# Optimization experiments

Measured on AMD Instinct MI355X. Metric: run time of the kernel, lower is better.

## Reference

```python
"""Hybrid parallel-head-group backbone block for a latent diffusion / flow-matching generator.

Four layers of one trunk. Each layer is a single mixer sub-layer: adaLN-modulated
pre-RMSNorm, ONE combined input projection whose columns are partitioned among three
head groups (A: differential attention with 2-D axial rotary, B: grouped-query attention
with 2-D axial rotary, C: 2-D neighbourhood attention with a learned relative-position
bias), each group widened with a SiLU gate path; the gated group outputs are
concatenated into ONE output projection and added to the residual through the adaLN gate.
Context tokens are an un-noised prefix sharing all layer weights, modulated by c_ctx,
reading only context tokens; latent queries attend in one softmax to their latent keys
plus all context keys.

Inputs : x (BATCH, SEQ, D_MODEL), c (BATCH, D_MODEL), ctx (BATCH, CTX_LEN, D_MODEL),
         c_ctx (D_MODEL,), per-layer stacked parameters (leading axis DEPTH).
Output : latent stream (BATCH, SEQ, D_MODEL).
"""
import math
import jax
import jax.numpy as jnp
from jax import lax
import numpy as np

D_MODEL = 1024
BATCH = 8
SEQ = 2048
DEPTH = 4

CTX_LEN = 256
GRID_W = 64
HEAD_DIM = 64
MIX_W = D_MODEL
A_HEADS = D_MODEL // (4 * HEAD_DIM)
A_DK = HEAD_DIM // 2
A_DV = HEAD_DIM
A_W = A_HEADS * HEAD_DIM
B_HEADS = 3 * D_MODEL // (8 * HEAD_DIM)
B_KV_HEADS = 2
B_W = B_HEADS * HEAD_DIM
B_KV_W = B_KV_HEADS * HEAD_DIM
C_HEADS = 3 * D_MODEL // (8 * HEAD_DIM)
C_W = C_HEADS * HEAD_DIM
WIN_H = 8
WIN_W = 16
Q_BLOCK = 128
ROPE_THETA = 10000.0
EPS = 1e-6
SPLIT_SIZES = (A_W, A_W, A_W, A_W, B_W, B_KV_W, B_KV_W, B_W, C_W, C_W, C_W, C_W)
IN_W = sum(SPLIT_SIZES)


def rms_norm(x, g):
    xf = x.astype(jnp.float32)
    y = xf * lax.rsqrt(jnp.mean(xf * xf, axis=-1, keepdims=True) + EPS)
    return (y * g.astype(jnp.float32)).astype(x.dtype)


def axial_rope(x, row, col):
    d = x.shape[-1]
    nf = d // 4
    inv = ROPE_THETA ** (-jnp.arange(nf, dtype=jnp.float32) / nf)
    ang = jnp.concatenate([row[:, None] * inv, col[:, None] * inv], axis=-1)
    shape = (1, x.shape[1]) + (1,) * (x.ndim - 3) + (d // 2,)
    cos = jnp.cos(ang).reshape(shape)
    sin = jnp.sin(ang).reshape(shape)
    xf = x.astype(jnp.float32)
    x1, x2 = xf[..., : d // 2], xf[..., d // 2:]
    return jnp.concatenate([x1 * cos - x2 * sin, x2 * cos + x1 * sin], axis=-1).astype(x.dtype)


def map_query_blocks(fn, q):
    b, s = q.shape[:2]
    nb = s // Q_BLOCK
    qb = jnp.moveaxis(q.reshape((b, nb, Q_BLOCK) + q.shape[2:]), 1, 0)
    out = lax.map(fn, qb)
    return jnp.moveaxis(out, 0, 1).reshape((b, s) + out.shape[3:])


def diff_attend(q, k, v, lam):
    s = jnp.einsum('bqhmd,bkhmd->bhmqk', q, k).astype(jnp.float32) * (q.shape[-1] ** -0.5)
    p = jax.nn.softmax(s, axis=-1)
    a = (p[:, :, 0] - lam * p[:, :, 1]).astype(v.dtype)
    return jnp.einsum('bhqk,bkhd->bqhd', a, v)


def gqa_attend(q, k, v):
    b, nq, h, d = q.shape
    kvh = k.shape[2]
    qg = q.reshape(b, nq, kvh, h // kvh, d)
    s = jnp.einsum('bqhgd,bkhd->bhgqk', qg, k).astype(jnp.float32) * (d ** -0.5)
    p = jax.nn.softmax(s, axis=-1).astype(v.dtype)
    o = jnp.einsum('bhgqk,bkhd->bqhgd', p, v)
    return o.reshape(b, nq, h * v.shape[-1])


def neighbourhood_attend(q, k, v, k_ctx, v_ctx, rpb, rows):
    b, s, h, d = q.shape
    kh = min(WIN_H, rows)
    kw = WIN_W
    scale = d ** -0.5
    qg = q.reshape(b, rows, GRID_W, h, d)
    kg = k.reshape(b, rows, GRID_W, h, d)
    vg = v.reshape(b, rows, GRID_W, h, d)
    r = jnp.arange(rows)
    cidx = jnp.arange(GRID_W)
    r0 = jnp.clip(r - kh // 2, 0, rows - kh)
    key_rows = r0[:, None] + jnp.arange(kh)
    k_blk = kg[:, key_rows]
    v_blk = vg[:, key_rows]
    c0 = jnp.clip(cidx - kw // 2, 0, GRID_W - kw)
    in_win = (cidx[None, :] >= c0[:, None]) & (cidx[None, :] < c0[:, None] + kw)
    dr = key_rows - r[:, None] + (WIN_H - 1)
    dc = jnp.clip(cidx[None, :] - cidx[:, None] + (WIN_W - 1), 0, 2 * WIN_W - 2)
    bias = rpb[:, dr[:, None, :, None], dc[None, :, None, :]]
    s_nb = jnp.einsum('brqhd,brkwhd->bhrqkw', qg, k_blk).astype(jnp.float32) * scale
    s_nb = s_nb + bias.astype(jnp.float32)[None]
    s_nb = jnp.where(in_win[:, None, :], s_nb, -jnp.inf)
    s_cx = jnp.einsum('brqhd,bchd->bhrqc', qg, k_ctx).astype(jnp.float32) * scale
    n_nb = kh * GRID_W
    sc = jnp.concatenate([s_nb.reshape(b, h, rows, GRID_W, n_nb), s_cx], axis=-1)
    p = jax.nn.softmax(sc, axis=-1).astype(v.dtype)
    p_nb = p[..., :n_nb].reshape(b, h, rows, GRID_W, kh, GRID_W)
    p_cx = p[..., n_nb:]
    o = jnp.einsum('bhrqkw,brkwhd->brqhd', p_nb, v_blk) + jnp.einsum('bhrqc,bchd->brqhd', p_cx, v_ctx)
    return o.reshape(b, s, h * d)


def split_proj(p):
    idx = np.cumsum(SPLIT_SIZES)[:-1].tolist()
    return jnp.split(p, idx, axis=-1)


def setup_inputs(seed: int = 0) -> dict:
    key = jax.random.key(seed)
    ks = jax.random.split(key, 22)
    nrm = jax.random.normal
    f32 = jnp.float32
    return {
        'x': nrm(ks[0], (BATCH, SEQ, D_MODEL), f32),
        'c': nrm(ks[1], (BATCH, D_MODEL), f32),
        'ctx': nrm(ks[2], (BATCH, CTX_LEN, D_MODEL), f32),
        'c_ctx': nrm(ks[3], (D_MODEL,), f32),
        'norm_g': 1.0 + 0.05 * nrm(ks[4], (DEPTH, D_MODEL), f32),
        'w_ada': nrm(ks[5], (DEPTH, D_MODEL, 3 * D_MODEL), f32) * (0.5 * D_MODEL ** -0.5),
        'b_ada': 0.01 * nrm(ks[6], (DEPTH, 3 * D_MODEL), f32),
        'w_in': nrm(ks[7], (DEPTH, D_MODEL, IN_W), f32) * (D_MODEL ** -0.5),
        'w_out': nrm(ks[8], (DEPTH, MIX_W, D_MODEL), f32) * (MIX_W ** -0.5),
        'diff_q_norm': 1.0 + 0.05 * nrm(ks[9], (DEPTH, A_DK), f32),
        'diff_k_norm': 1.0 + 0.05 * nrm(ks[10], (DEPTH, A_DK), f32),
        'lambda_q1': 0.1 * nrm(ks[11], (DEPTH, A_DK), f32),
        'lambda_k1': 0.1 * nrm(ks[12], (DEPTH, A_DK), f32),
        'lambda_q2': 0.1 * nrm(ks[13], (DEPTH, A_DK), f32),
        'lambda_k2': 0.1 * nrm(ks[14], (DEPTH, A_DK), f32),
        'diff_subln': 1.0 + 0.05 * nrm(ks[15], (DEPTH, A_DV), f32),
        'gqa_q_norm': 1.0 + 0.05 * nrm(ks[16], (DEPTH, HEAD_DIM), f32),
        'gqa_k_norm': 1.0 + 0.05 * nrm(ks[17], (DEPTH, HEAD_DIM), f32),
        'nat_q_norm': 1.0 + 0.05 * nrm(ks[18], (DEPTH, HEAD_DIM), f32),
        'nat_k_norm': 1.0 + 0.05 * nrm(ks[19], (DEPTH, HEAD_DIM), f32),
        'nat_rpb': 0.1 * nrm(ks[20], (DEPTH, C_HEADS, 2 * WIN_H - 1, 2 * WIN_W - 1), f32),
    }


def reference(x, c, ctx, c_ctx, norm_g, w_ada, b_ada, w_in, w_out, diff_q_norm, diff_k_norm,
              lambda_q1, lambda_k1, lambda_q2, lambda_k2, diff_subln, gqa_q_norm, gqa_k_norm,
              nat_q_norm, nat_k_norm, nat_rpb):
    b, s, _ = x.shape
    n_ctx = ctx.shape[1]
    rows = s // GRID_W
    t = jnp.arange(s)
    row = (t // GRID_W).astype(jnp.float32)
    col = (t % GRID_W).astype(jnp.float32)
    for l in range(DEPTH):
        lam_init = 0.8 - 0.6 * math.exp(-0.3 * l)
        sh, sc, gt = jnp.split(jax.nn.silu(c) @ w_ada[l] + b_ada[l], 3, axis=-1)
        sh_c, sc_c, gt_c = jnp.split(jax.nn.silu(c_ctx) @ w_ada[l] + b_ada[l], 3, axis=-1)
        h = rms_norm(x, norm_g[l]) * (1 + sc[:, None]) + sh[:, None]
        hc = rms_norm(ctx, norm_g[l]) * (1 + sc_c) + sh_c
        qa, ka, va, ga, qb, kb, vb, gb, qn, kn, vn, gn = split_proj(h @ w_in[l])
        qa_c, ka_c, va_c, ga_c, qb_c, kb_c, vb_c, gb_c, qn_c, kn_c, vn_c, gn_c = split_proj(hc @ w_in[l])

        lam = (jnp.exp(jnp.sum(lambda_q1[l] * lambda_k1[l])) - jnp.exp(jnp.sum(lambda_q2[l] * lambda_k2[l]))
               + lam_init).astype(jnp.float32)
        qa = axial_rope(rms_norm(qa.reshape(b, s, A_HEADS, 2, A_DK), diff_q_norm[l]), row, col)
        ka = axial_rope(rms_norm(ka.reshape(b, s, A_HEADS, 2, A_DK), diff_k_norm[l]), row, col)
        ka_c = rms_norm(ka_c.reshape(b, n_ctx, A_HEADS, 2, A_DK), diff_k_norm[l])
        va_c = va_c.reshape(b, n_ctx, A_HEADS, A_DV)
        ka_all = jnp.concatenate([ka, ka_c], axis=1)
        va_all = jnp.concatenate([va.reshape(b, s, A_HEADS, A_DV), va_c], axis=1)
        oa = map_query_blocks(lambda q_blk: diff_attend(q_blk, ka_all, va_all, lam), qa)
        ya = (rms_norm(oa, diff_subln[l]) * (1 - lam_init)).reshape(b, s, A_W) * jax.nn.silu(ga)

        qb = axial_rope(rms_norm(qb.reshape(b, s, B_HEADS, HEAD_DIM), gqa_q_norm[l]), row, col)
        kb = axial_rope(rms_norm(kb.reshape(b, s, B_KV_HEADS, HEAD_DIM), gqa_k_norm[l]), row, col)
        kb_c = rms_norm(kb_c.reshape(b, n_ctx, B_KV_HEADS, HEAD_DIM), gqa_k_norm[l])
        vb_c = vb_c.reshape(b, n_ctx, B_KV_HEADS, HEAD_DIM)
        kb_all = jnp.concatenate([kb, kb_c], axis=1)
        vb_all = jnp.concatenate([vb.reshape(b, s, B_KV_HEADS, HEAD_DIM), vb_c], axis=1)
        yb = map_query_blocks(lambda q_blk: gqa_attend(q_blk, kb_all, vb_all), qb) * jax.nn.silu(gb)

        qn = rms_norm(qn.reshape(b, s, C_HEADS, HEAD_DIM), nat_q_norm[l])
        kn = rms_norm(kn.reshape(b, s, C_HEADS, HEAD_DIM), nat_k_norm[l])
        kn_c = rms_norm(kn_c.reshape(b, n_ctx, C_HEADS, HEAD_DIM), nat_k_norm[l])
        vn_c = vn_c.reshape(b, n_ctx, C_HEADS, HEAD_DIM)
        yn = neighbourhood_attend(qn, kn, vn.reshape(b, s, C_HEADS, HEAD_DIM), kn_c, vn_c, nat_rpb[l], rows)
        yn = yn * jax.nn.silu(gn)

        y = jnp.concatenate([ya, yb, yn], axis=-1) @ w_out[l]

        if l < DEPTH - 1:
            qa_c = rms_norm(qa_c.reshape(b, n_ctx, A_HEADS, 2, A_DK), diff_q_norm[l])
            oa_c = diff_attend(qa_c, ka_c, va_c, lam)
            ya_c = (rms_norm(oa_c, diff_subln[l]) * (1 - lam_init)).reshape(b, n_ctx, A_W) * jax.nn.silu(ga_c)
            qb_c = rms_norm(qb_c.reshape(b, n_ctx, B_HEADS, HEAD_DIM), gqa_q_norm[l])
            yb_c = gqa_attend(qb_c, kb_c, vb_c) * jax.nn.silu(gb_c)
            qn_c = rms_norm(qn_c.reshape(b, n_ctx, C_HEADS, HEAD_DIM), nat_q_norm[l])
            yn_c = gqa_attend(qn_c, kn_c, vn_c) * jax.nn.silu(gn_c)
            ctx = ctx + gt_c * (jnp.concatenate([ya_c, yb_c, yn_c], axis=-1) @ w_out[l])

        x = x + gt[:, None] * y
    return x
```

## Files before the change

### kernel.hip

```cpp
#include <hip/hip_runtime.h>
#include <hip/hip_cooperative_groups.h>
#include <cstdio>
#include <cstdint>
namespace cg = cooperative_groups;

#ifndef DBL
#define DBL 0
#endif
#ifndef N_LAUNCH_MODE
#define N_LAUNCH_MODE 1
#endif

#define DI __device__ __forceinline__
typedef unsigned short bf16_t;
typedef short bf16x8 __attribute__((ext_vector_type(8)));
typedef short s16x4 __attribute__((ext_vector_type(4)));
typedef float f32x16 __attribute__((ext_vector_type(16)));
typedef __bf16 bf2_t __attribute__((ext_vector_type(2)));
typedef float f2_t __attribute__((ext_vector_type(2)));
#define MFMA(a, b, c) __builtin_amdgcn_mfma_f32_32x32x16_bf16((a), (b), (c), 0, 0, 0)

constexpr int D = 1024, NB = 8, SEQ = 2048, CTXL = 256, TPB = 2304, NTOK = NB * TPB, INW = 3584, DEPTH = 4, VW = 768;
constexpr int NTHREADS = 256;
constexpr int LDS_BYTES = 73728;
// ... 70 lines not shown
        const float v = r < 8 ? p.c[r * 1024 + k] : p.c_ctx[k];
        sc[i] = v / (1.f + expf(-v));
    }
    __syncthreads();
    const int col = tid & 31, kg = tid >> 5;
    float acc[9];
#pragma unroll
    for (int r = 0; r < 9; ++r) acc[r] = 0.f;
    const float* w = p.w_ada + ((size_t)l * 1024 + kg * 128) * 3072 + col0 + col;
#pragma unroll 8
    for (int k = 0; k < 128; ++k) {
        const float wv = w[(size_t)k * 3072];
#pragma unroll
        for (int r = 0; r < 9; ++r) acc[r] += sc[r * 1024 + kg * 128 + k] * wv;
    }
#pragma unroll
    for (int r = 0; r < 9; ++r) red[(kg * 9 + r) * 32 + col] = acc[r];
    __syncthreads();
    for (int i = tid; i < 9 * 32; i += 256) {
        const int r = i >> 5, cc = i & 31;
        float s = 0.f;
#pragma unroll
        for (int g = 0; g < 8; ++g) s += red[(g * 9 + r) * 32 + cc];
        p.mod[((size_t)l * 9 + r) * 3072 + col0 + cc] = s + p.b_ada[l * 3072 + col0 + cc];
    }
    __syncthreads();
}

DI void prologue_phase(const Params& p, char* smem) {
    const int nb = gridDim.x, bid = blockIdx.x, tid = otid();
    constexpr int N_ADA = DEPTH * 96, N_TIN = DEPTH * 16 * 56, N_TOUT = DEPTH * 16 * 16;
    for (int it = bid; it < N_ADA + N_TIN + N_TOUT; it += nb) {
        if (it < N_ADA) adaln_item(p, it, smem);
        else if (it < N_ADA + N_TIN) {
            const int j = it - N_ADA, l = j / (16 * 56), r = j % (16 * 56), kt = r / 56, nt = r % 56;
            transpose_item(p.w_in + (size_t)l * D * INW, p.wtin + (size_t)l * INW * D, D, INW, kt, nt, smem);
        } else {
            const int j = it - N_ADA - N_TIN, l = j / 256, r = j % 256, kt = r / 16, nt = r % 16;
            transpose_item(p.w_out + (size_t)l * D * D, p.wtout + (size_t)l * D * D, D, D, kt, nt, smem);
        }
    }
    const int gtid = bid * NTHREADS + tid, gn = nb * NTHREADS;
    const float l2t = 13.287712379549449f;
    for (int i = gtid; i < SEQ * 32; i += gn) {
        const int t = i >> 5, k = i & 31;
        const float pos = (k < 16) ? (float)(t >> 6) : (float)(t & 63);
        const float inv = exp2f(-(float)(k & 15) * (1.f / 16.f) * l2t);
        const float ang = pos * inv;
        p.rope64[2 * (k * SEQ + t)] = cosf(ang); p.rope64[2 * (k * SEQ + t) + 1] = sinf(ang);
    }
    for (int i = gtid; i < SEQ * 16; i += gn) {
        const int t = i >> 4, k = i & 15;
        const float pos = (k < 8) ? (float)(t >> 6) : (float)(t & 63);
        const float inv = exp2f(-(float)(k & 7) * (1.f / 8.f) * l2t);
        const float ang = pos * inv;
        p.rope32[2 * (k * SEQ + t)] = cosf(ang); p.rope32[2 * (k * SEQ + t) + 1] = sinf(ang);
    }
    if (bid == 0 && tid < DEPTH) {
        const int l = tid;
        float s1 = 0.f, s2 = 0.f;
        for (int i = 0; i < 32; ++i) { s1 += p.lq1[l * 32 + i] * p.lk1[l * 32 + i]; s2 += p.lq2[l * 32 + i] * p.lk2[l * 32 + i]; }
        p.lam[l] = expf(s1) - expf(s2) + lam_init_f(l);
        p.lam[4 + l] = 1.f - lam_init_f(l);
        float a = 0.f, bq = 0.f, c = 0.f, d2 = 0.f, e2 = 0.f, f2 = 0.f, g = 0.f;
        for (int i = 0; i < 32; ++i) { a = fmaxf(a, fabsf(p.dqn[l * 32 + i])); bq = fmaxf(bq, fabsf(p.dkn[l * 32 + i])); }
        for (int i = 0; i < 64; ++i) { c = fmaxf(c, fabsf(p.gqn[l * 64 + i])); d2 = fmaxf(d2, fabsf(p.gkn[l * 64 + i])); e2 = fmaxf(e2, fabsf(p.nqn[l * 64 + i])); f2 = fmaxf(f2, fabsf(p.nkn[l * 64 + i])); }
        for (int i = 0; i < 6 * 465; ++i) g = fmaxf(g, fabsf(p.rpb[(size_t)l * 6 * 465 + i]));
        p.lam[8 + l * 4 + 0] = 5.656854249f * a * bq * LOG2E * 1.001f;
        p.lam[8 + l * 4 + 1] = 8.f * c * d2 * LOG2E * 1.001f;
        p.lam[8 + l * 4 + 2] = (8.f * e2 * f2 + g) * LOG2E * 1.001f;
        p.lam[8 + l * 4 + 3] = 8.f * e2 * f2 * LOG2E * 1.001f;
    }
}

DI void norm_phase(const Params& p, int l) {
    const int tid_ = otid(), lane = tid_ & 63, wave = tid_ >> 6;
    const int gw = blockIdx.x * 4 + wave, nw = gridDim.x * 4;
    const float* g = p.norm_g + l * D;
    float4 gg[4];
#pragma unroll
    for (int j = 0; j < 4; ++j) gg[j] = *(const float4*)(g + 256 * j + 4 * lane);
    for (int row0 = gw; row0 < NTOK; row0 += 3 * nw) {
        float4 v[3][4];
        const float* md[3];
#pragma unroll
        for (int u = 0; u < 3; ++u) {
            const int row = row0 + u * nw;
            const int rc = row < NTOK ? row : gw;
            const int b = rc / TPB, t = rc % TPB;
            const float* src = src_row(p, l, b, t);
            md[u] = p.mod + ((size_t)l * 9 + (t < SEQ ? b : 8)) * 3072;
#pragma unroll
            for (int j = 0; j < 4; ++j) v[u][j] = *(const float4*)(src + 256 * j + 4 * lane);
        }
#pragma unroll
        for (int u = 0; u < 3; ++u) {
            const int row = row0 + u * nw;
            float4 sh[4], sc[4];
#pragma unroll
            for (int j = 0; j < 4; ++j) { sh[j] = *(const float4*)(md[u] + 256 * j + 4 * lane); sc[j] = *(const float4*)(md[u] + 1024 + 256 * j + 4 * lane); }
            float ss = 0.f;
#pragma unroll
            for (int j = 0; j < 4; ++j) ss += v[u][j].x * v[u][j].x + v[u][j].y * v[u][j].y + v[u][j].z * v[u][j].z + v[u][j].w * v[u][j].w;
#pragma unroll
            for (int o = 1; o < 64; o <<= 1) ss += __shfl_xor(ss, o);
            const float rstd = rsqrtf(ss * (1.f / D) + EPS);
            if (row < NTOK) {
                bf16_t* dst = p.hmix + (size_t)row * 32;
#pragma unroll
                for (int j = 0; j < 4; ++j) {
                    const int k = 256 * j + 4 * lane;
                    const float o0 = (v[u][j].x * rstd * gg[j].x) * (1.f + sc[j].x) + sh[j].x;
                    const float o1 = (v[u][j].y * rstd * gg[j].y) * (1.f + sc[j].y) + sh[j].y;
                    const float o2 = (v[u][j].z * rstd * gg[j].z) * (1.f + sc[j].z) + sh[j].z;
                    const float o3 = (v[u][j].w * rstd * gg[j].w) * (1.f + sc[j].w) + sh[j].w;
                    uint2 o; o.x = pk2(o0, o1); o.y = pk2(o2, o3);
                    *(uint2*)(dst + (size_t)(k >> 5) * NTOK * 32 + (k & 31)) = o;
                }
            }
        }
    }
}

typedef __attribute__((address_space(3))) unsigned lds_u32;
DI void dma16(const void* g, char* l) { __builtin_amdgcn_global_load_lds((const unsigned*)g, (lds_u32*)l, 16, 0, 0); }
template <bool VMODE, int TJ>
DI void gemm_mainloop(const bf16_t* __restrict__ W, const bf16_t* __restrict__ X, int NW, char* smem, f32x16 (&acc)[2][TJ]) {
    constexpr int XROWS = 64 * TJ, STAGE = (128 + XROWS) * 64, NPW = 2 + TJ;
    const int tid = otid(), lane = tid & 63, wave = tid >> 6, r = lane & 31, h = lane >> 5, wf = wave & 1, wt = wave >> 1;
    const int goff = (16 * wave + (lane >> 2)) * 32 + (((lane & 3) ^ (lane >> 4)) << 3);
    const bf16_t* wp = W + goff;
    const bf16_t* xp = X + goff;
    const size_t wks = (size_t)NW * 32, xks = (size_t)NTOK * 32;
    char* ld = smem + tid * 16;
#define G_ISSUE(ks_, buf_) do { \
    const bf16_t* wq_ = wp + (ks_) * wks; const bf16_t* xq_ = xp + (ks_) * xks; char* lb_ = ld + (buf_) * STAGE; \
    dma16(wq_, lb_); dma16(wq_ + 2048, lb_ + 4096); \
    _Pragma("unroll") for (int i_ = 0; i_ < TJ; ++i_) dma16(xq_ + i_ * 2048, lb_ + 8192 + i_ * 4096); } while (0)
    const int xr = (r >> 2) & 3;
    const int fo0 = r * 64 + (((0 + h) ^ xr) << 4), fo1 = r * 64 + (((2 + h) ^ xr) << 4);
    __syncthreads();
#define G_COMPUTE(slot_) do { \
        const char* sw = smem + (slot_) * STAGE + wf * 64 * 64; \
        const char* sx = smem + (slot_) * STAGE + 8192 + wt * (32 * TJ) * 64; \
        _Pragma("unroll") for (int s = 0; s < 2; ++s) { \
            const int fo = (s == 0) ? fo0 : fo1; \
            bf16x8 fw[2], fx[TJ]; \
            _Pragma("unroll") for (int i = 0; i < 2; ++i) fw[i] = *(const bf16x8*)(sw + i * 32 * 64 + fo); \
            _Pragma("unroll") for (int j = 0; j < TJ; ++j) fx[j] = *(const bf16x8*)(sx + j * 32 * 64 + fo); \
            _Pragma("unroll") for (int i = 0; i < 2; ++i) \
                _Pragma("unroll") for (int j = 0; j < TJ; ++j) \
                    acc[i][j] = VMODE ? MFMA(fx[j], fw[i], acc[i][j]) : MFMA(fw[i], fx[j], acc[i][j]); \
        } } while (0)
    if (TJ == 2) {
        G_ISSUE(0, 0);
        G_ISSUE(1, 1);
        for (int kp = 0; kp < 16; ++kp) {
            asm volatile("s_waitcnt vmcnt(0)" ::: "memory");
            __builtin_amdgcn_s_barrier();
            const int sl = (kp & 1) * 2;
            {
                const char* sw = smem + sl * STAGE + wf * 64 * 64;
                const char* sx = smem + sl * STAGE + 8192 + wt * (32 * TJ) * 64;
                bf16x8 fw[2], fx[TJ];
#pragma unroll
                for (int i = 0; i < 2; ++i) fw[i] = *(const bf16x8*)(sw + i * 32 * 64 + fo0);
#pragma unroll
                for (int j = 0; j < TJ; ++j) fx[j] = *(const bf16x8*)(sx + j * 32 * 64 + fo0);
                __builtin_amdgcn_sched_barrier(0);
                if (kp + 1 < 16) { G_ISSUE(2 * kp + 2, 2 - sl); G_ISSUE(2 * kp + 3, 3 - sl); }
                __builtin_amdgcn_sched_barrier(0);
#pragma unroll
                for (int i = 0; i < 2; ++i)
#pragma unroll
                    for (int j = 0; j < TJ; ++j) acc[i][j] = VMODE ? MFMA(fx[j], fw[i], acc[i][j]) : MFMA(fw[i], fx[j], acc[i][j]);
#pragma unroll
                for (int i = 0; i < 2; ++i) fw[i] = *(const bf16x8*)(sw + i * 32 * 64 + fo1);
#pragma unroll
                for (int j = 0; j < TJ; ++j) fx[j] = *(const bf16x8*)(sx + j * 32 * 64 + fo1);
#pragma unroll
                for (int i = 0; i < 2; ++i)
#pragma unroll
                    for (int j = 0; j < TJ; ++j) acc[i][j] = VMODE ? MFMA(fx[j], fw[i], acc[i][j]) : MFMA(fw[i], fx[j], acc[i][j]);
            }
            G_COMPUTE(sl + 1);
        }
    } else {
        G_ISSUE(0, 0);
        G_ISSUE(1, 1);
        int bc = 0, bn = 2;
        for (int ks = 0; ks < 32; ++ks) {
            if (ks < 31) asm volatile("s_waitcnt vmcnt(6)" ::: "memory");
            else asm volatile("s_waitcnt vmcnt(0)" ::: "memory");
            __builtin_amdgcn_s_barrier();
            const char* sw = smem + bc * STAGE + wf * 64 * 64;
            const char* sx = smem + bc * STAGE + 8192 + wt * (32 * TJ) * 64;
            bf16x8 fw[2], fx[TJ], gw[2], gx[TJ];
#pragma unroll
            for (int i = 0; i < 2; ++i) fw[i] = *(const bf16x8*)(sw + i * 32 * 64 + fo0);
#pragma unroll
            for (int j = 0; j < TJ; ++j) fx[j] = *(const bf16x8*)(sx + j * 32 * 64 + fo0);
            __builtin_amdgcn_sched_barrier(0);
            if (ks + 2 < 32) G_ISSUE(ks + 2, bn);
            __builtin_amdgcn_sched_barrier(0);
#pragma unroll
            for (int i = 0; i < 2; ++i) gw[i] = *(const bf16x8*)(sw + i * 32 * 64 + fo1);
#pragma unroll
            for (int j = 0; j < TJ; ++j) gx[j] = *(const bf16x8*)(sx + j * 32 * 64 + fo1);
#pragma unroll
            for (int i = 0; i < 2; ++i)
#pragma unroll
                for (int j = 0; j < TJ; ++j) acc[i][j] = VMODE ? MFMA(fx[j], fw[i], acc[i][j]) : MFMA(fw[i], fx[j], acc[i][j]);
#pragma unroll
            for (int i = 0; i < 2; ++i)
#pragma unroll
                for (int j = 0; j < TJ; ++j) acc[i][j] = VMODE ? MFMA(gx[j], gw[i], acc[i][j]) : MFMA(gw[i], gx[j], acc[i][j]);
            bc = (bc == 2) ? 0 : bc + 1; bn = (bn == 2) ? 0 : bn + 1;
        }
    }
#undef G_COMPUTE
    __syncthreads();
#undef G_ISSUE
}

template <int TJ>
DI void zero_acc(f32x16 (&acc)[2][TJ]) {
#pragma unroll
    for (int i = 0; i < 2; ++i)
#pragma unroll
        for (int j = 0; j < TJ; ++j)
#pragma unroll
            for (int e = 0; e < 16; ++e) acc[i][j][e] = 0.f;
}

DI void stage_quad_bf16(char* sb, int row, int c16, int half, uint2 v) { *(uint2*)(sb + row * 128 + ((c16 ^ (row & 7)) << 4) + (half << 3)) = v; }
template <int NIT>
DI void stage_flush_bf16(const char* sb, bf16_t* gdst, int lane) {
#pragma unroll
    for (int it = 0; it < NIT; ++it) {
        const int c = lane + 64 * it, row = c >> 3, lc = (c & 7) ^ (row & 7);
        const u32x4_t v = *(const u32x4_t*)(sb + c * 16);
        *(u32x4_t*)(gdst + row * 64 + lc * 8) = v;
    }
}
DI void store_tile_bf16(bf16_t* orow, const f32x16& a, int h) {
#pragma unroll
    for (int q = 0; q < 4; ++q) {
        uint2 o; o.x = pk2(a[4 * q], a[4 * q + 1]); o.y = pk2(a[4 * q + 2], a[4 * q + 3]);
        *(uint2*)(orow + 8 * q + 4 * h) = o;
    }
}

DI void epi_inproj(const Params& p, int l, int mtile, int n0, f32x16 (&acc)[2][4], char* smem) {
    const int tid = otid(), lane = tid & 63, wave = tid >> 6, r = lane & 31, h = lane >> 5, wf = wave & 1, wt = wave >> 1;
    char* sb = smem + wave * 16384;
    const int b = mtile / 9, tt = mtile % 9, t0 = tt * 256;
    const bool latent = tt < 8;
    const int nw = n0 + 64 * wf;
    int type; const float* nwt = nullptr; bool rope = false;
    if (n0 < 256) { type = 2; nwt = p.dqn + l * 32; rope = true; }
    else if (n0 < 512) { type = 2; nwt = p.dkn + l * 32; rope = true; }
    else if (n0 < 1024) { type = 1; }
    else if (n0 < 1408) { type = 3; nwt = p.gqn + l * 64; rope = true; }
    else if (n0 < 1536) { type = 3; nwt = p.gkn + l * 64; rope = true; }
    else if (n0 < 2048) { type = 1; }
    else if (n0 < 2432) { type = 3; nwt = p.nqn + l * 64; }
    else if (n0 < 2816) { type = 3; nwt = p.nkn + l * 64; }
    else { type = 1; }
    rope = rope && latent;
    const float qs = (n0 < 256) ? 0.17677669529663687f * LOG2E : ((n0 >= 1024 && n0 < 1408) || (n0 >= 2048 && n0 < 2432)) ? 0.125f * LOG2E : 1.f;
#pragma unroll
    for (int j = 0; j < 4; ++j) {
        const int t = t0 + 128 * wt + 32 * j + r;
        if (type == 1) {
#pragma unroll
            for (int i = 0; i < 2; ++i) {
#pragma unroll
                for (int e = 0; e < 16; ++e) acc[i][j][e] = silu_f(acc[i][j][e]);
            }
        } else if (type == 3) {
            float ss = 0.f;
#pragma unroll
            for (int i = 0; i < 2; ++i)
#pragma unroll
                for (int e = 0; e < 16; ++e) ss += acc[i][j][e] * acc[i][j][e];
            ss += __shfl_xor(ss, 32);
            const float rstd = rsqrtf(ss * (1.f / 64.f) + EPS) * qs;
#pragma unroll
            for (int i = 0; i < 2; ++i)
#pragma unroll
                for (int q = 0; q < 4; ++q) {
                    const float4 w4 = *(const float4*)(nwt + 32 * i + 8 * q + 4 * h);
                    acc[i][j][4 * q + 0] *= rstd * w4.x; acc[i][j][4 * q + 1] *= rstd * w4.y;
                    acc[i][j][4 * q + 2] *= rstd * w4.z; acc[i][j][4 * q + 3] *= rstd * w4.w;
                }
            if (rope) {
                const float* tab = p.rope64 + (size_t)t * 2;
#pragma unroll
                for (int q = 0; q < 4; ++q) {
#pragma unroll
                    for (int e = 0; e < 4; ++e) {
                        const float2 cs = *(const float2*)(tab + (size_t)(8 * q + 4 * h + e) * (SEQ * 2));
                        const float x1 = acc[0][j][4 * q + e], x2 = acc[1][j][4 * q + e];
                        acc[0][j][4 * q + e] = x1 * cs.x - x2 * cs.y;
                        acc[1][j][4 * q + e] = x2 * cs.x + x1 * cs.y;
                    }
                }
            }
        } else {
#pragma unroll
            for (int i = 0; i < 2; ++i) {
                float ss = 0.f;
#pragma unroll
                for (int e = 0; e < 16; ++e) ss += acc[i][j][e] * acc[i][j][e];
                ss += __shfl_xor(ss, 32);
                const float rstd = rsqrtf(ss * (1.f / 32.f) + EPS) * qs;
#pragma unroll
                for (int q = 0; q < 4; ++q) {
                    const float4 w4 = *(const float4*)(nwt + 8 * q + 4 * h);
                    acc[i][j][4 * q + 0] *= rstd * w4.x; acc[i][j][4 * q + 1] *= rstd * w4.y;
                    acc[i][j][4 * q + 2] *= rstd * w4.z; acc[i][j][4 * q + 3] *= rstd * w4.w;
                }
                if (rope) {
                    const float* tab = p.rope32 + (size_t)t * 2;
#pragma unroll
                    for (int q = 0; q < 2; ++q) {
#pragma unroll
                        for (int e = 0; e < 4; ++e) {
                            const float2 cs = *(const float2*)(tab + (size_t)(8 * q + 4 * h + e) * (SEQ * 2));
                            const float x1 = acc[i][j][4 * q + e], x2 = acc[i][j][4 * q + 8 + e];
                            acc[i][j][4 * q + e] = x1 * cs.x - x2 * cs.y;
                            acc[i][j][4 * q + 8 + e] = x2 * cs.x + x1 * cs.y;
                        }
                    }
                }
            }
        }
#pragma unroll
        for (int i = 0; i < 2; ++i)
#pragma unroll
            for (int q = 0; q < 4; ++q) {
                uint2 o; o.x = pk2(acc[i][j][4 * q], acc[i][j][4 * q + 1]); o.y = pk2(acc[i][j][4 * q + 2], acc[i][j][4 * q + 3]);
                stage_quad_bf16(sb, 32 * j + r, 4 * i + q, h, o);
            }
    }
    stage_flush_bf16<16>(sb, p.qkv + ((size_t)(nw >> 6) * NTOK + (size_t)b * TPB + t0 + 128 * wt) * 64, lane);
}

DI void epi_v(const Params& p, int mtile, int vf0, f32x16 (&acc)[2][4], char* smem) {
    const int tid = otid(), lane = tid & 63, wave = tid >> 6, r = lane & 31, h = lane >> 5, wf = wave & 1, wt = wave >> 1;
    const int b = mtile / 9, t0 = (mtile % 9) * 256;
    char* sb = smem + wave * 16384;
#pragma unroll
    for (int i = 0; i < 2; ++i)
#pragma unroll
        for (int j = 0; j < 4; ++j)
#pragma unroll
            for (int q = 0; q < 4; ++q) {
                uint2 o; o.x = pk2(acc[i][j][4 * q], acc[i][j][4 * q + 1]); o.y = pk2(acc[i][j][4 * q + 2], acc[i][j][4 * q + 3]);
                stage_quad_bf16(sb + (j >> 1) * 8192, 32 * i + r, 4 * (j & 1) + 2 * (q >> 1) + h, q & 1, o);
            }
    bf16_t* g0 = p.vT + (((size_t)b * 12 + (vf0 >> 6) + wf) * 36 + (t0 >> 6) + 2 * wt) * 4096;
    stage_flush_bf16<8>(sb, g0, lane);
    stage_flush_bf16<8>(sb + 8192, g0 + 4096, lane);
}

DI void inproj_phase(const Params& p, int l, char* smem) {
    constexpr int NT = 28, MT = NTOK / 256;
    const bool xmap = gridDim.x == 512;
    const int xcd = blockIdx.x & 7, xj = blockIdx.x >> 3;
    for (int it = 0;; ++it) {
        int mtile, nt;
        if (xmap) {
            if (it >= 4 || xj >= 63) break;
            mtile = 9 * xcd + (xj % 9); nt = 7 * it + (xj / 9);
        } else {
            const int tile = blockIdx.x + it * gridDim.x;
            if (tile >= MT * NT) break;
            mtile = tile / NT; nt = tile % NT;
        }
        const int n0 = nt * 128;
        const bf16_t* W = p.wtin + (size_t)l * INW * D + (size_t)n0 * 32;
        const bf16_t* X = p.hmix + (size_t)mtile * 256 * 32;
        f32x16 acc[2][4];
        zero_acc<4>(acc);
        int vf0 = -1;
        if (n0 >= 512 && n0 < 768) vf0 = n0 - 512;
        else if (n0 >= 1536 && n0 < 1664) vf0 = 256 + (n0 - 1536);
        else if (n0 >= 2816 && n0 < 3200) vf0 = 384 + (n0 - 2816);
        if (vf0 >= 0) { gemm_mainloop<true, 4>(W, X, INW, smem, acc); epi_v(p, mtile, vf0, acc, smem); }
        else { gemm_mainloop<false, 4>(W, X, INW, smem, acc); epi_inproj(p, l, mtile, n0, acc, smem); }
    }
}

DI void outproj_phase(const Params& p, int l, char* smem) {
    constexpr int NT = 8, MT = NTOK / 128;
    const int tid = otid(), lane = tid & 63, wave = tid >> 6, r = lane & 31, h = lane >> 5, wf = wave & 1, wt = wave >> 1;
    const bool xmap = gridDim.x == 512;
    const int xcd = blockIdx.x & 7, xj = blockIdx.x >> 3;
    const int mper = (l == DEPTH - 1) ? 16 : 18;
    for (int it = 0;; ++it) {
        int mtile, nt;
        if (xmap) {
            const int idx = it * 64 + xj;
            if (idx >= mper * 8) break;
            mtile = 18 * xcd + (idx >> 3); nt = idx & 7;
        } else {
            const int tile = blockIdx.x + it * gridDim.x;
            if (tile >= MT * NT) break;
            mtile = tile / NT; nt = tile % NT;
            if (l == DEPTH - 1 && (mtile % 18) >= 16) continue;
        }
        const int n0 = nt * 128;
        const int b = mtile / 18, tt = mtile % 18, t0 = tt * 128;
        const bf16_t* W = p.wtout + (size_t)l * D * D + (size_t)n0 * 32;
        const bf16_t* X = p.hmix + (size_t)mtile * 128 * 32;
        f32x16 acc[2][2];
        zero_acc<2>(acc);
        gemm_mainloop<false, 2>(W, X, D, smem, acc);
        if (DBL & 8) { zero_acc<2>(acc); gemm_mainloop<false, 2>(W, X, D, smem, acc); }
        const float* gt = p.mod + ((size_t)l * 9 + (tt < 16 ? b : 8)) * 3072 + 2048 + n0 + 64 * wf;
        const float* xs = src_row(p, l, b, t0 + 64 * wt) + n0 + 64 * wf;
        float* xd = dst_row(p, b, t0 + 64 * wt) + n0 + 64 * wf;
        char* sb = smem + wave * 8192;
        float4 xo[2][8];
#pragma unroll
        for (int i = 0; i < 2; ++i)
#pragma unroll
            for (int it = 0; it < 8; ++it) {
                const int c = lane + 64 * it, row = c >> 3, f = 32 * i + 4 * ((c & 7) ^ (row & 7));
                xo[i][it] = *(const float4*)(xs + (size_t)row * D + f);
            }
#pragma unroll
        for (int i = 0; i < 2; ++i) {
#pragma unroll
            for (int j = 0; j < 2; ++j)
#pragma unroll
                for (int q = 0; q < 4; ++q) {
                    const int row = 32 * j + r, c16 = 2 * q + h;
                    float4 y; y.x = acc[i][j][4 * q]; y.y = acc[i][j][4 * q + 1]; y.z = acc[i][j][4 * q + 2]; y.w = acc[i][j][4 * q + 3];
                    *(float4*)(sb + row * 128 + ((c16 ^ (row & 7)) << 4)) = y;
                }
#pragma unroll
            for (int it = 0; it < 8; ++it) {
                const int c = lane + 64 * it, row = c >> 3, f = 32 * i + 4 * ((c & 7) ^ (row & 7));
                const float4 y = *(const float4*)(sb + c * 16);
                const float4 g4 = *(const float4*)(gt + f);
                float4 o;
                o.x = xo[i][it].x + g4.x * y.x; o.y = xo[i][it].y + g4.y * y.y; o.z = xo[i][it].z + g4.z * y.z; o.w = xo[i][it].w + g4.w * y.w;
                *(float4*)(xd + (size_t)row * D + f) = o;
            }
        }
    }
}

constexpr int ATT_SLOT = 16384, ATT_V = 8192, ATT_BIAS = 49152;
#define KV_ISSUE(tile_, slot_) do { \
    const bf16_t* kp_ = kbase + (size_t)(tile_) * 4096 + kvoff; const bf16_t* vp_ = vbase + (size_t)(tile_) * 4096 + kvoff; \
    char* lp_ = smem + (slot_) * ATT_SLOT + tid * 16; \
    dma16(kp_, lp_); dma16(kp_ + 2048, lp_ + 4096); dma16(vp_, lp_ + ATT_V); dma16(vp_ + 2048, lp_ + ATT_V + 4096); } while (0)

DI bf16x8 pack8(const f32x16& x, int s) {
    union { unsigned u[4]; bf16x8 v; } o;
    o.u[0] = pk2(x[8 * s + 0], x[8 * s + 1]); o.u[1] = pk2(x[8 * s + 2], x[8 * s + 3]);
    o.u[2] = pk2(x[8 * s + 4], x[8 * s + 5]); o.u[3] = pk2(x[8 * s + 6], x[8 * s + 7]);
    return o.v;
}
DI bf16x8 ldv_frag(const char* sv, int drow, int c, int xr) {
    return *(const bf16x8*)(sv + drow * 128 + ((c ^ xr) << 4));
}

DI void softmax_tile(f32x16 (&S)[2], float& lsum) {
    f2_t ps = {0.f, 0.f};
#pragma unroll
    for (int t = 0; t < 2; ++t)
#pragma unroll
        for (int e = 0; e < 16; e += 2) {
            f2_t pv; pv.x = __builtin_amdgcn_exp2f(S[t][e]); pv.y = __builtin_amdgcn_exp2f(S[t][e + 1]);
            S[t][e] = pv.x; S[t][e + 1] = pv.y;
            ps += pv;
        }
    lsum += ps.x + ps.y;
}
DI void pv_tile(const f32x16 (&S)[2], f32x16 (&O)[2], const bf16x8 (&vf)[8]) {
#pragma unroll
    for (int s = 0; s < 4; ++s) {
        const bf16x8 pf = pack8(S[s >> 1], s & 1);
#pragma unroll
        for (int dt = 0; dt < 2; ++dt) O[dt] = MFMA(vf[2 * s + dt], pf, O[dt]);
    }
}

template <int KIND>
DI void attn_unit(const Params& p, int l, int b, int head, int qt, int qcol, int kcol, int vfeat, int gcol, int mixcol,
                  int t1, int n1, int t2, int n2, char* smem) {
    const int tid = otid(), lane = tid & 63, wave = tid >> 6, r = lane & 31, h = lane >> 5;
    const int tq = qt * 128 + 32 * wave + r;
    const size_t qrow = (size_t)b * TPB + tq;
    const bf16_t* kbase = p.qkv + ((size_t)(kcol >> 6) * NTOK + (size_t)b * TPB) * 64;
    const bf16_t* vbase = p.vT + ((size_t)b * 12 + (vfeat >> 6)) * 36 * 4096;
    const int nt = n1 + n2;

    bf16x8 qf[4];
    {
        const bf16_t* qp = p.qkv + ((size_t)(qcol >> 6) * NTOK + qrow) * 64 + 8 * h;
#pragma unroll
        for (int s = 0; s < 4; ++s) qf[s] = *(const bf16x8*)(qp + 16 * s);
    }
    int nrow = 0, r0w = 0, qc = 0, c0 = 0;
    if (KIND == 2) {
        nrow = 2 * qt + (wave >> 1); r0w = min(max(nrow - 4, 0), 24);
        qc = 32 * (wave & 1) + r; c0 = min(max(qc - 8, 0), 48);
        float* bias = (float*)(smem + ATT_BIAS);
        for (int i = tid; i < 15 * 32; i += NTHREADS) { const int rr = i >> 5, cc = i & 31; bias[i] = cc < 31 ? p.rpb[((size_t)l * 6 + head) * 465 + rr * 31 + cc] * LOG2E : -INFINITY; }
    }
    int bcol[2][16];
    if (KIND == 2) {
#pragma unroll
        for (int t = 0; t < 2; ++t)
#pragma unroll
            for (int e = 0; e < 16; ++e) {
                const int kc = 32 * t + crow(e, h);
                bcol[t][e] = ((unsigned)(kc - c0) < 16u) ? (kc - qc + 15) * 4 : 31 * 4;
            }
    }
    f32x16 O0[2], O1[2];
#pragma unroll
    for (int t = 0; t < 2; ++t)
#pragma unroll
        for (int e = 0; e < 16; ++e) { O0[t][e] = 0.f; O1[t][e] = 0.f; }
    float l0 = 0.f, l1 = 0.f;
    const float zb = p.lam[8 + l * 4 + ((KIND == 1 && qcol >= 2048) ? 3 : KIND)];
    f32x16 cz;
#pragma unroll
    for (int e = 0; e < 16; ++e) cz[e] = -zb;

    const int kvoff = (8 * wave + (lane >> 3)) * 64 + (((lane & 7) ^ (((wave & 1) << 2) | (lane >> 4))) << 3);
    const int xr = (r >> 1) & 7;
    __syncthreads();
    KV_ISSUE(t1, 0);
    if (nt > 1) KV_ISSUE((1 < n1) ? t1 + 1 : t2 + (1 - n1), 1);
    int sc = 0, sn = 2;
    for (int it = 0; it < nt; ++it) {
        const int tile = (it < n1) ? t1 + it : t2 + (it - n1);
        if (it + 1 < nt) asm volatile("s_waitcnt vmcnt(4)" ::: "memory"); else asm volatile("s_waitcnt vmcnt(0)" ::: "memory");
        __builtin_amdgcn_s_barrier();
        const char* sk = smem + sc * ATT_SLOT;
        const char* sv = sk + ATT_V;
        bool active = true;
        if (KIND == 2 && tile < 32) active = (tile >= r0w) && (tile < r0w + 8);
        bf16x8 kf[8], vf[8];
        if (active) {
#pragma unroll
            for (int s = 0; s < 4; ++s)
#pragma unroll
                for (int t = 0; t < 2; ++t) kf[2 * s + t] = *(const bf16x8*)(sk + (32 * t + r) * 128 + (((2 * s + h) ^ xr) << 4));
        }
        __builtin_amdgcn_sched_barrier(0);
        if (it + 2 < nt) { const int nx = (it + 2 < n1) ? t1 + it + 2 : t2 + (it + 2 - n1); KV_ISSUE(nx, sn); }
        sc = (sc == 2) ? 0 : sc + 1; sn = (sn == 2) ? 0 : sn + 1;
        __builtin_amdgcn_sched_barrier(0);
        if (active) {
#define LOAD_VF() do { \
            __builtin_amdgcn_sched_barrier(0); \
            _Pragma("unroll") for (int s = 0; s < 4; ++s) \
                _Pragma("unroll") for (int dt = 0; dt < 2; ++dt) vf[2 * s + dt] = ldv_frag(sv, 32 * dt + r, 2 * s + h, xr); \
            __builtin_amdgcn_sched_barrier(0); } while (0)
            if (KIND == 0) {
                f32x16 S0[2], S1[2];
#pragma unroll
                for (int t = 0; t < 2; ++t) { S0[t] = MFMA(kf[t], qf[0], cz); S1[t] = MFMA(kf[4 + t], qf[2], cz); }
#pragma unroll
                for (int t = 0; t < 2; ++t) { S0[t] = MFMA(kf[2 + t], qf[1], S0[t]); S1[t] = MFMA(kf[6 + t], qf[3], S1[t]); }
                LOAD_VF();
                softmax_tile(S0, l0);
                pv_tile(S0, O0, vf);
                softmax_tile(S1, l1);
                pv_tile(S1, O1, vf);
            } else {
                f32x16 S[2];
#pragma unroll
                for (int t = 0; t < 2; ++t) S[t] = MFMA(kf[t], qf[0], cz);
#pragma unroll
                for (int s = 1; s < 4; ++s)
#pragma unroll
                    for (int t = 0; t < 2; ++t) S[t] = MFMA(kf[2 * s + t], qf[s], S[t]);
                LOAD_VF();
                if (KIND == 2 && tile < 32) {
                    const char* brow = smem + ATT_BIAS + (tile - nrow + 7) * 128;
#pragma unroll
                    for (int t = 0; t < 2; ++t)
#pragma unroll
                        for (int e = 0; e < 16; ++e) S[t][e] += *(const float*)(brow + bcol[t][e]);
                }
                softmax_tile(S, l0);
                pv_tile(S, O0, vf);
            }
#undef LOAD_VF
        }
    }
    l0 += __shfl_xor(l0, 32);
    const float inv0 = 1.f / l0;
    const int tid_e = otid();
    const size_t qrow_e = (size_t)b * TPB + qt * 128 + 32 * (tid_e >> 6) + (tid_e & 31);
// ... 218 lines not shown
```

Before: 2.056 ms.

## Split context out-projection tiles into half-height tiles to balance the tail wave

The out-projection phase's tile scheduling changes. Under the XCD-aware mapping, each block now runs exactly two full 128-row latent tiles. The context-token tiles, which made a third wave that only 16 of 64 blocks worked on, are split into 64-row half tiles spread over 32 blocks. To make the narrower TJ=1 tiles efficient, the GEMM mainloop gets a deeper 6-slot prefetch ring for TJ=1, keeping more loads in flight. This shortens the phase's load-imbalance tail, at the cost of lower arithmetic intensity on the half tiles and more complex slot bookkeeping.

```diff
diff --git a/kernel.hip b/kernel.hip
--- a/kernel.hip
+++ b/kernel.hip
@@ -246,13 +246,17 @@
                 _Pragma("unroll") for (int j = 0; j < TJ; ++j) \
                     acc[i][j] = VMODE ? MFMA(fx[j], fw[i], acc[i][j]) : MFMA(fw[i], fx[j], acc[i][j]); \
         } } while (0)
-    if (TJ == 2) {
+    if (TJ <= 2) {
+        constexpr int NSL = (TJ == 1) ? 6 : 4;
         G_ISSUE(0, 0);
         G_ISSUE(1, 1);
+        if (TJ == 1) { G_ISSUE(2, 2); G_ISSUE(3, 3); }
+        int sl = 0;
         for (int kp = 0; kp < 16; ++kp) {
-            asm volatile("s_waitcnt vmcnt(0)" ::: "memory");
+            if (TJ == 1 && kp + 1 < 16) asm volatile("s_waitcnt vmcnt(6)" ::: "memory");
+            else asm volatile("s_waitcnt vmcnt(0)" ::: "memory");
             __builtin_amdgcn_s_barrier();
-            const int sl = (kp & 1) * 2;
+            const int sn2 = (TJ == 1) ? ((sl + 4 >= NSL) ? sl + 4 - NSL : sl + 4) : 2 - sl;
             {
                 const char* sw = smem + sl * STAGE + wf * 64 * 64;
                 const char* sx = smem + sl * STAGE + 8192 + wt * (32 * TJ) * 64;
@@ -262,7 +266,8 @@
 #pragma unroll
                 for (int j = 0; j < TJ; ++j) fx[j] = *(const bf16x8*)(sx + j * 32 * 64 + fo0);
                 __builtin_amdgcn_sched_barrier(0);
-                if (kp + 1 < 16) { G_ISSUE(2 * kp + 2, 2 - sl); G_ISSUE(2 * kp + 3, 3 - sl); }
+                if (TJ == 1) { if (kp + 2 < 16) { G_ISSUE(2 * kp + 4, sn2); G_ISSUE(2 * kp + 5, sn2 + 1); } }
+                else if (kp + 1 < 16) { G_ISSUE(2 * kp + 2, sn2); G_ISSUE(2 * kp + 3, sn2 + 1); }
                 __builtin_amdgcn_sched_barrier(0);
 #pragma unroll
                 for (int i = 0; i < 2; ++i)
@@ -278,6 +283,7 @@
                     for (int j = 0; j < TJ; ++j) acc[i][j] = VMODE ? MFMA(fx[j], fw[i], acc[i][j]) : MFMA(fw[i], fx[j], acc[i][j]);
             }
             G_COMPUTE(sl + 1);
+            sl = (sl + 2 >= NSL) ? 0 : sl + 2;
         }
     } else {
         G_ISSUE(0, 0);
@@ -487,63 +493,62 @@
     }
 }
 
+template <int TJ>
+DI void outproj_tile(const Params& p, int l, char* smem, int b, int trow0, int n0) {
+    const int tid = otid(), lane = tid & 63, wave = tid >> 6, r = lane & 31, h = lane >> 5, wf = wave & 1, wt = wave >> 1;
+    const bf16_t* W = p.wtout + (size_t)l * D * D + (size_t)n0 * 32;
+    const bf16_t* X = p.hmix + ((size_t)b * TPB + trow0) * 32;
+    f32x16 acc[2][TJ];
+    zero_acc<TJ>(acc);
+    gemm_mainloop<false, TJ>(W, X, D, smem, acc);
+    if (DBL & 8) { zero_acc<TJ>(acc); gemm_mainloop<false, TJ>(W, X, D, smem, acc); }
+    const float* gt = p.mod + ((size_t)l * 9 + (trow0 < SEQ ? b : 8)) * 3072 + 2048 + n0 + 64 * wf;
+    const float* xs = src_row(p, l, b, trow0 + 32 * TJ * wt) + n0 + 64 * wf;
+    float* xd = dst_row(p, b, trow0 + 32 * TJ * wt) + n0 + 64 * wf;
+    char* sb = smem + wave * 8192;
+    float4 xo[2][4 * TJ];
+#pragma unroll
+    for (int i = 0; i < 2; ++i)
+#pragma unroll
+        for (int it = 0; it < 4 * TJ; ++it) {
+            const int c = lane + 64 * it, row = c >> 3, f = 32 * i + 4 * ((c & 7) ^ (row & 7));
+            xo[i][it] = *(const float4*)(xs + (size_t)row * D + f);
+        }
+#pragma unroll
+    for (int i = 0; i < 2; ++i) {
+#pragma unroll
+        for (int j = 0; j < TJ; ++j)
+#pragma unroll
+            for (int q = 0; q < 4; ++q) {
+                const int row = 32 * j + r, c16 = 2 * q + h;
+                float4 y; y.x = acc[i][j][4 * q]; y.y = acc[i][j][4 * q + 1]; y.z = acc[i][j][4 * q + 2]; y.w = acc[i][j][4 * q + 3];
+                *(float4*)(sb + row * 128 + ((c16 ^ (row & 7)) << 4)) = y;
+            }
+#pragma unroll
+        for (int it = 0; it < 4 * TJ; ++it) {
+            const int c = lane + 64 * it, row = c >> 3, f = 32 * i + 4 * ((c & 7) ^ (row & 7));
+            const float4 y = *(const float4*)(sb + c * 16);
+            const float4 g4 = *(const float4*)(gt + f);
+            float4 o;
+            o.x = xo[i][it].x + g4.x * y.x; o.y = xo[i][it].y + g4.y * y.y; o.z = xo[i][it].z + g4.z * y.z; o.w = xo[i][it].w + g4.w * y.w;
+            *(float4*)(xd + (size_t)row * D + f) = o;
+        }
+    }
+}
 DI void outproj_phase(const Params& p, int l, char* smem) {
     constexpr int NT = 8, MT = NTOK / 128;
-    const int tid = otid(), lane = tid & 63, wave = tid >> 6, r = lane & 31, h = lane >> 5, wf = wave & 1, wt = wave >> 1;
     const bool xmap = gridDim.x == 512;
     const int xcd = blockIdx.x & 7, xj = blockIdx.x >> 3;
-    const int mper = (l == DEPTH - 1) ? 16 : 18;
-    for (int it = 0;; ++it) {
-        int mtile, nt;
-        if (xmap) {
-            const int idx = it * 64 + xj;
-            if (idx >= mper * 8) break;
-            mtile = 18 * xcd + (idx >> 3); nt = idx & 7;
-        } else {
-            const int tile = blockIdx.x + it * gridDim.x;
-            if (tile >= MT * NT) break;
-            mtile = tile / NT; nt = tile % NT;
-            if (l == DEPTH - 1 && (mtile % 18) >= 16) continue;
-        }
-        const int n0 = nt * 128;
-        const int b = mtile / 18, tt = mtile % 18, t0 = tt * 128;
-        const bf16_t* W = p.wtout + (size_t)l * D * D + (size_t)n0 * 32;
-        const bf16_t* X = p.hmix + (size_t)mtile * 128 * 32;
-        f32x16 acc[2][2];
-        zero_acc<2>(acc);
-        gemm_mainloop<false, 2>(W, X, D, smem, acc);
-        if (DBL & 8) { zero_acc<2>(acc); gemm_mainloop<false, 2>(W, X, D, smem, acc); }
-        const float* gt = p.mod + ((size_t)l * 9 + (tt < 16 ? b : 8)) * 3072 + 2048 + n0 + 64 * wf;
-        const float* xs = src_row(p, l, b, t0 + 64 * wt) + n0 + 64 * wf;
-        float* xd = dst_row(p, b, t0 + 64 * wt) + n0 + 64 * wf;
-        char* sb = smem + wave * 8192;
-        float4 xo[2][8];
-#pragma unroll
-        for (int i = 0; i < 2; ++i)
-#pragma unroll
-            for (int it = 0; it < 8; ++it) {
-                const int c = lane + 64 * it, row = c >> 3, f = 32 * i + 4 * ((c & 7) ^ (row & 7));
-                xo[i][it] = *(const float4*)(xs + (size_t)row * D + f);
-            }
-#pragma unroll
-        for (int i = 0; i < 2; ++i) {
-#pragma unroll
-            for (int j = 0; j < 2; ++j)
-#pragma unroll
-                for (int q = 0; q < 4; ++q) {
-                    const int row = 32 * j + r, c16 = 2 * q + h;
-                    float4 y; y.x = acc[i][j][4 * q]; y.y = acc[i][j][4 * q + 1]; y.z = acc[i][j][4 * q + 2]; y.w = acc[i][j][4 * q + 3];
-                    *(float4*)(sb + row * 128 + ((c16 ^ (row & 7)) << 4)) = y;
-                }
-#pragma unroll
-            for (int it = 0; it < 8; ++it) {
-                const int c = lane + 64 * it, row = c >> 3, f = 32 * i + 4 * ((c & 7) ^ (row & 7));
-                const float4 y = *(const float4*)(sb + c * 16);
-                const float4 g4 = *(const float4*)(gt + f);
-                float4 o;
-                o.x = xo[i][it].x + g4.x * y.x; o.y = xo[i][it].y + g4.y * y.y; o.z = xo[i][it].z + g4.z * y.z; o.w = xo[i][it].w + g4.w * y.w;
-                *(float4*)(xd + (size_t)row * D + f) = o;
-            }
+    const bool ctxu = l < DEPTH - 1;
+    if (xmap) {
+#pragma unroll 1
+        for (int it = 0; it < 2; ++it) { const int idx = it * 64 + xj; outproj_tile<2>(p, l, smem, xcd, (idx >> 3) * 128, (idx & 7) * 128); }
+        if (ctxu && xj < 32) { const int tile = xj >> 1; outproj_tile<1>(p, l, smem, xcd, SEQ + (tile >> 3) * 128 + (xj & 1) * 64, (tile & 7) * 128); }
+    } else {
+        for (int tile = blockIdx.x; tile < MT * NT; tile += gridDim.x) {
+            const int mtile = tile / NT, nt = tile % NT;
+            if (!ctxu && (mtile % 18) >= 16) continue;
+            outproj_tile<2>(p, l, smem, mtile / 18, (mtile % 18) * 128, nt * 128);
         }
     }
 }
```

New measurement: 2.059 ms (median of 2 runs). About the same (+0.2%).
